# Performance work log

Measured on AMD Instinct MI355X. Metric: run time of the kernel, lower is better.

The kernel has to match this reference:

```python
import math
import jax, jax.numpy as jnp
from jax import lax

D_MODEL = 4096
BATCH = 2
SEQ = 8192
DEPTH = 2

D_MIX = D_MODEL
HEAD_DIM = 128
ATTN_GROUPS = ((128, 1), (512, 4), (2048, 16))
ATTN_HEADS_PER_GROUP = 4
ATTN_HEADS = ATTN_HEADS_PER_GROUP * len(ATTN_GROUPS)
D_ATTN = ATTN_HEADS * HEAD_DIM
ATTN_BLOCK = 128
ROPE_THETA = 500000.0
ROPE_DIM = HEAD_DIM // 4
D_SSM = 1536
SSM_HEAD_DIM = 64
SSM_HEADS = D_SSM // SSM_HEAD_DIM
SSM_GROUPS = 4
SSM_STATE = 128
SSM_CONV = 4
SSM_CHUNK = 128
D_XBC = D_SSM + 2 * SSM_GROUPS * SSM_STATE
D_SC = D_MIX - D_ATTN - D_SSM
SC_CONV = 3
D_IN = 3 * D_ATTN + D_SSM + D_XBC + SSM_HEADS + 3 * D_SC
D_FF = 4 * D_MODEL
D_PLE = 256
DN_ALPHA = (2.0 * DEPTH) ** 0.25
DN_BETA = (8.0 * DEPTH) ** -0.25
LN_EPS = 1e-5
RMS_EPS = 1e-5


def layer_norm(x, g, b):
    xf = x.astype(jnp.float32)
    mu = jnp.mean(xf, axis=-1, keepdims=True)
    var = jnp.mean(jnp.square(xf - mu), axis=-1, keepdims=True)
    return ((xf - mu) * lax.rsqrt(var + LN_EPS) * g.astype(jnp.float32) + b.astype(jnp.float32)).astype(x.dtype)


def causal_dwconv(x, w, b=None):
    k_len, ch = w.shape
    y = lax.conv_general_dilated(x, w[:, None, :].astype(x.dtype), window_strides=(1,),
                                 padding=[(k_len - 1, 0)],
                                 dimension_numbers=('NWC', 'WIO', 'NWC'),
                                 feature_group_count=ch)
    if b is not None:
        y = y + b.astype(x.dtype)
    return y


def split_projection(u):
    sizes = (D_ATTN, D_ATTN, D_ATTN, D_SSM, D_XBC, SSM_HEADS, D_SC, D_SC, D_SC)
    offs = []
    acc = 0
    for s in sizes[:-1]:
        acc += s
        offs.append(acc)
    return jnp.split(u, offs, axis=-1)


def partial_rope(x, pos):
    half = ROPE_DIM // 2
    inv_freq = ROPE_THETA ** (-jnp.arange(half, dtype=jnp.float32) / half)
    ang = pos.astype(jnp.float32)[:, None] * inv_freq[None, :]
    cos = jnp.cos(ang)[None, :, None, :]
    sin = jnp.sin(ang)[None, :, None, :]
    x1 = x[..., :half].astype(jnp.float32)
    x2 = x[..., half:ROPE_DIM].astype(jnp.float32)
    rot = jnp.concatenate([x1 * cos - x2 * sin, x2 * cos + x1 * sin], axis=-1).astype(x.dtype)
    return jnp.concatenate([rot, x[..., ROPE_DIM:]], axis=-1)


def dilated_window_attention(q, k, v, window, dilation):
    bsz, s_len, n_h, d_h = q.shape
    n_back = window // dilation
    blk = ATTN_BLOCK
    assert n_back <= blk
    span = dilation * blk
    s_pad = -(-s_len // span) * span
    sub_len = s_pad // dilation
    n_blk = sub_len // blk

    def to_blocks(t):
        t = jnp.pad(t, ((0, 0), (0, s_pad - s_len), (0, 0), (0, 0)))
        t = t.reshape(bsz, sub_len, dilation, n_h, d_h).swapaxes(1, 2)
        return t.reshape(bsz, dilation, n_blk, blk, n_h, d_h)

    def with_prev(t):
        prev = jnp.pad(t, ((0, 0), (0, 0), (1, 0), (0, 0), (0, 0), (0, 0)))[:, :, :-1]
        return jnp.concatenate([prev, t], axis=3)

    qb = to_blocks(q)
    kb = with_prev(to_blocks(k))
    vb = with_prev(to_blocks(v))
    scores = jnp.einsum('brnqhd,brnkhd->brnhqk', qb, kb,
                        preferred_element_type=jnp.float32) * (d_h ** -0.5)
    qi = jnp.arange(blk)[:, None]
    ki = jnp.arange(2 * blk)[None, :]
    dist = blk + qi - ki
    first = jnp.arange(n_blk)[:, None, None] == 0
    valid = (dist >= 0) & (dist <= n_back) & ~(first & (ki < blk))
    scores = jnp.where(valid[None, None, :, None], scores, -jnp.inf)
    m = jnp.max(scores, axis=-1, keepdims=True)
    w = jnp.exp(scores - m)
    den = jnp.sum(w, axis=-1, keepdims=True)
    o = jnp.einsum('brnhqk,brnkhd->brnqhd', w, vb.astype(jnp.float32)) / jnp.swapaxes(den, 3, 4)
    lse = jnp.swapaxes((m + jnp.log(den))[..., 0], 3, 4)

    def from_blocks(t):
        rest = t.shape[4:]
        t = t.reshape(bsz, dilation, sub_len, *rest).swapaxes(1, 2)
        return t.reshape(bsz, s_pad, *rest)[:, :s_len]

    return from_blocks(o).astype(q.dtype), from_blocks(lse)


def dilated_attention_mixer(q, k, v, pos):
    bsz, s_len, _ = q.shape
    q = partial_rope(q.reshape(bsz, s_len, ATTN_HEADS, HEAD_DIM), pos)
    k = partial_rope(k.reshape(bsz, s_len, ATTN_HEADS, HEAD_DIM), pos)
    v = v.reshape(bsz, s_len, ATTN_HEADS, HEAD_DIM)
    outs, lses = [], []
    for g, (window, dil) in enumerate(ATTN_GROUPS):
        hs = slice(g * ATTN_HEADS_PER_GROUP, (g + 1) * ATTN_HEADS_PER_GROUP)
        o, l = dilated_window_attention(q[:, :, hs], k[:, :, hs], v[:, :, hs], window, dil)
        outs.append(o)
        lses.append(l)
    mix_w = jax.nn.softmax(jnp.stack(lses, axis=2), axis=2)
    o = jnp.stack(outs, axis=2).astype(jnp.float32) * mix_w[..., None]
    return o.reshape(bsz, s_len, D_ATTN).astype(q.dtype)


def ssd_chunked(x, dt, a, b_in, c_in):
    bsz, s_len, n_h, hd = x.shape
    n_g, n_s = b_in.shape[2], b_in.shape[3]
    hpg = n_h // n_g
    q_len = SSM_CHUNK
    n_c = s_len // q_len
    xdt = (x.astype(jnp.float32) * dt[..., None]).reshape(bsz, n_c, q_len, n_g, hpg, hd)
    adt = (dt * a).reshape(bsz, n_c, q_len, n_g, hpg)
    bc = b_in.astype(jnp.float32).reshape(bsz, n_c, q_len, n_g, n_s)
    cc = c_in.astype(jnp.float32).reshape(bsz, n_c, q_len, n_g, n_s)
    a_cs = jnp.cumsum(adt, axis=2)
    seg = a_cs[:, :, :, None] - a_cs[:, :, None, :]
    causal = jnp.tril(jnp.ones((q_len, q_len), dtype=bool))[:, :, None, None]
    decay = jnp.exp(jnp.where(causal, seg, -jnp.inf))
    cb = jnp.einsum('bclgn,bcsgn->bclsg', cc, bc)
    y_diag = jnp.einsum('bclsg,bclsgj,bcsgjp->bclgjp', cb, decay, xdt)
    decay_to_end = jnp.exp(a_cs[:, :, -1:] - a_cs)
    states = jnp.einsum('bcsgn,bcsgj,bcsgjp->bcgjpn', bc, decay_to_end, xdt)
    chunk_decay = jnp.exp(a_cs[:, :, -1])

    def step(h, inp):
        st, dec = inp
        return h * dec[..., None, None] + st, h

    h0 = jnp.zeros((bsz, n_g, hpg, hd, n_s), jnp.float32)
    _, prev = lax.scan(step, h0, (states.swapaxes(0, 1), chunk_decay.swapaxes(0, 1)))
    prev = prev.swapaxes(0, 1)
    y_off = jnp.einsum('bclgn,bcgjpn,bclgj->bclgjp', cc, prev, jnp.exp(a_cs))
    return (y_diag + y_off).reshape(bsz, s_len, n_h, hd)


def ssd_mixer(z, xbc, dt_raw, conv_w, conv_b, dt_bias, a_log, d_skip, norm_w):
    bsz, s_len, _ = z.shape
    xbc = jax.nn.silu(causal_dwconv(xbc, conv_w, conv_b))
    xs, bs, cs = jnp.split(xbc, [D_SSM, D_SSM + SSM_GROUPS * SSM_STATE], axis=-1)
    xs = xs.reshape(bsz, s_len, SSM_HEADS, SSM_HEAD_DIM)
    bs = bs.reshape(bsz, s_len, SSM_GROUPS, SSM_STATE)
    cs = cs.reshape(bsz, s_len, SSM_GROUPS, SSM_STATE)
    dt = jax.nn.softplus(dt_raw.astype(jnp.float32) + dt_bias.astype(jnp.float32))
    a = -jnp.exp(a_log.astype(jnp.float32))
    y = ssd_chunked(xs, dt, a, bs, cs) + d_skip.astype(jnp.float32)[:, None] * xs.astype(jnp.float32)
    y = y.reshape(bsz, s_len, D_SSM) * jax.nn.silu(z.astype(jnp.float32))
    yg = y.reshape(bsz, s_len, SSM_GROUPS, D_SSM // SSM_GROUPS)
    yg = yg * lax.rsqrt(jnp.mean(jnp.square(yg), axis=-1, keepdims=True) + RMS_EPS)
    return (yg.reshape(bsz, s_len, D_SSM) * norm_w.astype(jnp.float32)).astype(z.dtype)


def short_conv_mixer(b_gate, c_gate, h, conv_w):
    return b_gate * causal_dwconv(c_gate * h, conv_w)


def setup_inputs(seed: int = 0) -> dict:
    key = jax.random.key(seed)
    ks = jax.random.split(key, 24)
    f32 = jnp.float32
    nrm = lambda k, shape, scale: jax.random.normal(k, shape, f32) * scale
    x = nrm(ks[0], (BATCH, SEQ, D_MODEL), 1.0)
    p = nrm(ks[1], (DEPTH, BATCH, SEQ, D_PLE), 1.0)
    w_in = nrm(ks[2], (DEPTH, D_MODEL, D_IN), D_MODEL ** -0.5)
    ssm_conv_w = nrm(ks[3], (DEPTH, SSM_CONV, D_XBC), SSM_CONV ** -0.5)
    ssm_conv_b = nrm(ks[4], (DEPTH, D_XBC), 0.02)
    dt0 = jnp.exp(jax.random.uniform(ks[5], (DEPTH, SSM_HEADS), f32,
                                     minval=math.log(1e-3), maxval=math.log(1e-1)))
    ssm_dt_bias = dt0 + jnp.log(-jnp.expm1(-dt0))
    ssm_a_log = jnp.log(jax.random.uniform(ks[6], (DEPTH, SSM_HEADS), f32, minval=1.0, maxval=16.0))
    ssm_d = 1.0 + nrm(ks[7], (DEPTH, SSM_HEADS), 0.1)
    ssm_norm_w = 1.0 + nrm(ks[8], (DEPTH, D_SSM), 0.1)
    sc_conv_w = nrm(ks[9], (DEPTH, SC_CONV, D_SC), SC_CONV ** -0.5)
    w_out = nrm(ks[10], (DEPTH, D_MIX, D_MODEL), DN_BETA * D_MIX ** -0.5)
    ln1_g = 1.0 + nrm(ks[11], (DEPTH, D_MODEL), 0.05)
    ln1_b = nrm(ks[12], (DEPTH, D_MODEL), 0.02)
    w_up = nrm(ks[13], (DEPTH, D_MODEL, D_FF), D_MODEL ** -0.5)
    w_down = nrm(ks[14], (DEPTH, D_FF, D_MODEL), DN_BETA * D_FF ** -0.5)
    ln2_g = 1.0 + nrm(ks[15], (DEPTH, D_MODEL), 0.05)
    ln2_b = nrm(ks[16], (DEPTH, D_MODEL), 0.02)
    w_pe = nrm(ks[17], (DEPTH, D_PLE, D_MODEL), DN_BETA * D_PLE ** -0.5)
    w_gate = nrm(ks[18], (DEPTH, D_MODEL, D_MODEL), D_MODEL ** -0.5)
    ln3_g = 1.0 + nrm(ks[19], (DEPTH, D_MODEL), 0.05)
    ln3_b = nrm(ks[20], (DEPTH, D_MODEL), 0.02)
    return {'x': x, 'p': p, 'w_in': w_in, 'ssm_conv_w': ssm_conv_w, 'ssm_conv_b': ssm_conv_b,
            'ssm_dt_bias': ssm_dt_bias, 'ssm_a_log': ssm_a_log, 'ssm_d': ssm_d,
            'ssm_norm_w': ssm_norm_w, 'sc_conv_w': sc_conv_w, 'w_out': w_out,
# ... rest of the reference not shown
```

## Files before the change

### kernel.hip

```cpp
#ifndef EMU
#include <hip/hip_runtime.h>
#endif
#include <cstdio>
#include <cstdint>
#include <type_traits>

#ifndef CFG_BATCH
#define CFG_BATCH 2
#endif
#ifndef CFG_SEQ
#define CFG_SEQ 8192
#endif
#ifndef CFG_DM
#define CFG_DM 4096
#endif
#ifndef CFG_DFF
#define CFG_DFF 16384
#endif
#ifndef ONE_LAUNCH
#define ONE_LAUNCH 1
#endif

#ifdef EMU
#define LAS
// ... 299 lines not shown
#undef PG8_LDA
#undef PG8_LDB
#undef PG8_MMA
#undef PG8_WAIT_V
#undef PG8_WAIT_L
#undef PG8_BAR
#undef PG8_SCHED
}
}


constexpr int BATCH = CFG_BATCH, SEQ = CFG_SEQ, DM = CFG_DM, DFF = CFG_DFF, DEPTH = 2;
constexpr int M = BATCH * SEQ, NCH = SEQ / 128;
constexpr int DMIX = 4096, DPLE = 256, D_IN = 11800;
constexpr int NU = 12032;
constexpr int UQ = 0, UK = 1536, UV = 3072, UZ = 4608, UX = 6144, UB = 7680, UC = 8192, USB = 8704, USC = 9728, USH = 10752, UDT = 11776;
constexpr float LN_EPS = 1e-5f, RMS_EPS = 1e-5f, DN_ALPHA = 1.41421356237f, ATT_SCALE = 0.08838834764831845f;
static_assert(SEQ % 2048 == 0 && M % 256 == 0 && DM % 256 == 0 && DFF % 256 == 0 && DM <= DMIX, "shape");
constexpr int NQKV = 4608, NREST = NU - NQKV;
constexpr size_t WINB_OFF = (size_t)NQKV * DM;
DI int remap_u(int n) { return n < 8704 ? n : (n < 8728 ? UDT + (n - 8704) : n - 24); }

constexpr int CAT_PITCH = ATT_FP8 ? 3328 : 4096;
constexpr int CAT_SSM = ATT_FP8 ? 768 : 1536, CAT_SC = CAT_SSM + 1536;
constexpr int ATT_PITCH = ATT_FP8 ? 1536 : CAT_PITCH;
typedef pg8::bf16_t bf16;
typedef pg8::f32x4 f32x4;
typedef pg8::u32x4 u32x4;
typedef pg8::bf16x8 bf16x8;
typedef pg8::u32x2 u32x2;
typedef short s16x4 __attribute__((ext_vector_type(4)));

constexpr size_t al256(size_t x) { return (x + 255) & ~(size_t)255; }
constexpr size_t WS_CTL = 0, CTL_BYTES = 1u << 20;
constexpr size_t WS_WIN = WS_CTL + CTL_BYTES;
constexpr size_t WS_WOUT = WS_WIN + al256((size_t)NU * DM * 2);
constexpr size_t WS_WUP = WS_WOUT + al256((size_t)DM * DMIX * 2);
constexpr size_t WS_WDN = WS_WUP + al256((size_t)DFF * DM * 2);
constexpr size_t WS_WGT = WS_WDN + al256((size_t)DM * DFF * 2);
constexpr size_t WS_WPE = WS_WGT + al256((size_t)DM * DM * 2);
constexpr size_t WS_XB = WS_WPE + al256((size_t)DM * DPLE * 2);
constexpr size_t WS_XF = WS_XB + al256((size_t)M * DM * 2);
constexpr size_t WS_CAT = WS_XF + al256((size_t)M * DM * 2);
constexpr size_t WS_PB = WS_CAT + al256((size_t)M * DMIX * 2);
constexpr size_t WS_LSE = WS_PB + al256((size_t)DEPTH * M * DPLE * 2);
constexpr size_t WS_ROPE = WS_LSE + al256((size_t)M * 12 * 4);
constexpr size_t WS_CD = WS_ROPE + al256((size_t)SEQ * 32 * 4);
constexpr size_t WS_EMB = WS_CD + al256((size_t)BATCH * NCH * 24 * 4);
constexpr size_t WS_YS = WS_EMB + al256((size_t)M * DM * 2);
constexpr size_t WS_XC = WS_YS + al256((size_t)256 * 6 * 16 * 512 * 4);
constexpr size_t WS_PVB = WS_XC + al256((size_t)M * 2560 * 2);
constexpr size_t WS_X8 = WS_PVB + al256((size_t)BATCH * NCH * 24 * 8192 * 2);
constexpr size_t WS_SA = WS_X8 + al256((size_t)M * DM);
constexpr size_t WS_SW = WS_SA + al256((size_t)M * 4);
constexpr size_t WS_SWG = WS_SW + al256((size_t)DFF * 4);
constexpr size_t WS_ATT = WS_SWG + al256((size_t)DM * 4);
constexpr size_t WS_BIG = WS_ATT + al256((size_t)M * 1536 * 2);
constexpr size_t BIG_U_BYTES = al256((size_t)M * NU * 2), BIG_ST_BYTES = al256((size_t)BATCH * NCH * 24 * 64 * 128 * 4), BIG_H_BYTES = al256((size_t)M * DFF * 2);
constexpr size_t BIG_BYTES = (BIG_U_BYTES + BIG_ST_BYTES) > BIG_H_BYTES ? (BIG_U_BYTES + BIG_ST_BYTES) : BIG_H_BYTES;
constexpr size_t WS_END = WS_BIG + BIG_BYTES;

constexpr int RING_BYTES = 139264;
constexpr int MISC_OFF = RING_BYTES;
constexpr int LDS_BYTES = 147456;

DI float bf2f(unsigned short b) { return __uint_as_float(((unsigned)b) << 16); }
DI unsigned short f2bf(float f) { unsigned u = __float_as_uint(f); return (unsigned short)((u + 0x7fffu + ((u >> 16) & 1u)) >> 16); }
DI unsigned pk2(float lo, float hi) { return (unsigned)f2bf(lo) | ((unsigned)f2bf(hi) << 16); }
DI float rcp_f(float x) { return __builtin_amdgcn_rcpf(x); }
DI float silu_f(float x) { return x * rcp_f(1.f + __expf(-x)); }
DI float softplus_f(float x) { return (x > 0.f ? x : 0.f) + log1pf(__expf(-fabsf(x))); }
#ifdef EMU
DI bf16x8 tr_read2(const bf16* p_lo, const bf16* p_hi) { const emu_s16x4 a = emu_tr_read_b64(p_lo), b = emu_tr_read_b64(p_hi); return __builtin_shufflevector(a, b, 0, 1, 2, 3, 4, 5, 6, 7); }
#else
DI bf16x8 tr_read2(const LAS bf16* p_lo, const LAS bf16* p_hi) { s16x4 a, b;
    asm volatile("ds_read_b64_tr_b16 %0, %2\n\tds_read_b64_tr_b16 %1, %3\n\ts_waitcnt lgkmcnt(0)" : "=&v"(a), "=&v"(b) : "v"((unsigned)(size_t)p_lo), "v"((unsigned)(size_t)p_hi) : "memory");
    return __builtin_shufflevector(a, b, 0, 1, 2, 3, 4, 5, 6, 7); }
#endif
#ifdef EMU
DI float shfl_f(float v, int src) { return emu::shfl_idx(v, src); }
#else
DI float shfl_f(float v, int src) { return __int_as_float(__builtin_amdgcn_ds_bpermute(src << 2, __float_as_int(v))); }
#endif
DI float wave_sum(float v, int lane) {
#pragma unroll
    for (int o = 1; o < 64; o <<= 1) v += shfl_f(v, lane ^ o);
    return v; }
DI float wave_max(float v, int lane) {
#pragma unroll
    for (int o = 1; o < 64; o <<= 1) v = fmaxf(v, shfl_f(v, lane ^ o));
    return v; }

#ifdef EMU
DI unsigned char* ld_ws(unsigned char* p) { return p; }
DI float* ld_out(float* p) { return p; }
DI int ld_grid() { return (int)gridDim.x; }
#else
DI int ld_grid() { int v; asm volatile("s_load_dword %0, %1, 0xc0\n\ts_waitcnt lgkmcnt(0)" : "=s"(v) : "s"(__builtin_amdgcn_kernarg_segment_ptr())); return v; }
DI unsigned long long karg_u64_168() { unsigned long long v; asm volatile("s_load_dwordx2 %0, %1, 0xa8\n\ts_waitcnt lgkmcnt(0)" : "=s"(v) : "s"(__builtin_amdgcn_kernarg_segment_ptr())); return v; }
DI unsigned long long karg_u64_176() { unsigned long long v; asm volatile("s_load_dwordx2 %0, %1, 0xb0\n\ts_waitcnt lgkmcnt(0)" : "=s"(v) : "s"(__builtin_amdgcn_kernarg_segment_ptr())); return v; }
DI unsigned char* ld_ws(unsigned char*) { return (unsigned char*)(GAS unsigned char*)karg_u64_176(); }
DI float* ld_out(float*) { return (float*)(GAS float*)karg_u64_168(); }
#endif
#define XB_TMO      128
#define XB_XCNT(j)  (256  + 64 * (j))
#define XB_XSUB(j)  (1280 + 64 * (j))
#define XB_XGEN(j)  (2304 + 64 * (j))
#define XB_TOP      3328
#define XB_TOPGEN   3392
#define XCD_BAR_WORDS 3456
#define XB_SPIN_CAP (1u << 18)

__device__ __forceinline__ unsigned xb_ld(unsigned* p)              { return __hip_atomic_load(p, __ATOMIC_RELAXED, __HIP_MEMORY_SCOPE_AGENT); }
__device__ __forceinline__ unsigned xb_add(unsigned* p, unsigned v) { return __hip_atomic_fetch_add(p, v, __ATOMIC_RELAXED, __HIP_MEMORY_SCOPE_AGENT); }
__device__ __forceinline__ unsigned xb_xcc_id() { return (unsigned)__builtin_amdgcn_s_getreg((3 << 11) | 20) & 0xFu; }
#define XB_SPIN(cond, bar) do { unsigned _sp = 0; while (cond) { __builtin_amdgcn_s_sleep(1); \
    if ((++_sp & 255u) == 0u) { if (xb_ld(&(bar)[XB_TMO])) break; if (_sp > XB_SPIN_CAP) { atomicAdd(&(bar)[XB_TMO], 1u); break; } } } } while (0)

struct XcdBarrier {
    unsigned* bar; unsigned x;
    volatile LAS unsigned* st;
};

__device__ __forceinline__ XcdBarrier xcd_barrier_post(unsigned* bar, volatile LAS unsigned* st) {
    XcdBarrier b; b.bar = bar; b.x = xb_xcc_id(); b.st = st;
    if (threadIdx.x == 0) (void)xb_add(&bar[XB_XCNT(b.x)], 1u);
    return b;
}
__device__ __forceinline__ void xcd_barrier_complete(unsigned* bar, unsigned x, unsigned& nloc, unsigned& nx) {
    const unsigned G = (unsigned)ld_grid();
    unsigned sum, cnt, mine, sp = 0u;
    for (;;) {
        sum = 0u; cnt = 0u; mine = 0u;
#pragma unroll
        for (unsigned j = 0; j < 16; ++j) { const unsigned c = xb_ld(&bar[XB_XCNT(j)]); sum += c; cnt += (c > 0u) ? 1u : 0u; mine = (j == x) ? c : mine; }
        if (sum == G) break;
        __builtin_amdgcn_s_sleep(1);
        if ((++sp & 255u) == 0u) { if (xb_ld(&bar[XB_TMO])) break; if (sp > XB_SPIN_CAP) { atomicAdd(&bar[XB_TMO], 1u); break; } }
    }
    nloc = mine > 0u ? mine : 1u; nx = cnt > 0u ? cnt : 1u;
}

__device__ __forceinline__ void xcd_barrier(const XcdBarrier& b) {
    WAIT_VM0();
    __syncthreads();
    if (threadIdx.x == 0) {
        unsigned* bar = b.bar;
        __builtin_amdgcn_s_waitcnt(0);
        unsigned nloc = b.st[0], nx = b.st[1];
        if (nloc == 0u) { xcd_barrier_complete(bar, b.x, nloc, nx); b.st[0] = nloc; b.st[1] = nx; }
        const unsigned old = xb_add(&bar[XB_XSUB(b.x)], 1u);
        const unsigned gen = old / nloc;
        if (old + 1u == (gen + 1u) * nloc) {
            __builtin_amdgcn_fence(__ATOMIC_RELEASE, "agent");
            WAIT_VM0();
            const unsigned og = xb_add(&bar[XB_TOP], 1u);
            const unsigned tg = og / nx;
            if (og + 1u == (tg + 1u) * nx) xb_add(&bar[XB_TOPGEN], 1u);
            else XB_SPIN(xb_ld(&bar[XB_TOPGEN]) == tg, bar);
            __builtin_amdgcn_fence(__ATOMIC_ACQUIRE, "agent");
            xb_add(&bar[XB_XGEN(b.x)], 1u);
            WAIT_VM0();
        } else {
            XB_SPIN(xb_ld(&bar[XB_XGEN(b.x)]) == gen, bar);
            __builtin_amdgcn_fence(__ATOMIC_ACQUIRE, "agent");
            WAIT_VM0();
        }
    }
    __syncthreads();
}

constexpr int PTAB_OFF = MISC_OFF + 256;
DI const float* inp(LAS unsigned char* lds, int i) { const LAS unsigned* t = (const LAS unsigned*)(lds + PTAB_OFF) + 2 * i;
    const unsigned lo = __builtin_amdgcn_readfirstlane(t[0]), hi = __builtin_amdgcn_readfirstlane(t[1]); return (const float*)(const GAS float*)(((unsigned long long)hi << 32) | (unsigned long long)lo); }
DI unsigned char* opq(unsigned char* p) { unsigned lo = __builtin_amdgcn_readfirstlane((unsigned)(size_t)p), hi = __builtin_amdgcn_readfirstlane((unsigned)((size_t)p >> 32)); OPAQUE_S(lo); OPAQUE_S(hi); return (unsigned char*)(GAS unsigned char*)(((size_t)hi << 32) | (size_t)lo); }
struct Params { const float* in[21]; float* out; unsigned char* ws; int ph_lo, ph_hi; int grid, pad; };
enum { I_X = 0, I_P, I_WIN, I_CW, I_CB, I_DTB, I_ALOG, I_SD, I_NW, I_SCW, I_WOUT, I_L1G, I_L1B, I_WUP, I_WDN, I_L2G, I_L2B, I_WPE, I_WGT, I_L3G, I_L3B };

template <bool REMAP> DI void transpose_item(const float* W, int K, int N, bf16* WT, LAS float* scr, int item, int lane, int row_off = 0, int dpitch = 0, int koff = 0) {
    const int nblk = (N + 63) / 64, kb = item / nblk, nb = item % nblk, k0 = 64 * kb, n0 = 64 * nb;
    const int r4 = lane >> 4, c4 = lane & 15, nl = n0 + 4 * c4;
    f32x4 v[16];
#pragma unroll
    for (int i = 0; i < 16; ++i) v[i] = nl < N ? NT_LOAD((const f32x4*)(W + (size_t)(k0 + 4 * i + r4) * N + nl)) : (f32x4){0.f, 0.f, 0.f, 0.f};
#pragma unroll
    for (int i = 0; i < 16; ++i) { LAS float* d = scr + (4 * i + r4) * 65 + 4 * c4; d[0] = v[i][0]; d[1] = v[i][1]; d[2] = v[i][2]; d[3] = v[i][3]; }
    WAVE_SYNC();
#pragma unroll
    for (int j = 0; j < 8; ++j) { const int chunk = lane + 64 * j, nn = chunk >> 3, kc = chunk & 7, n = n0 + nn; const LAS float* s = scr + (8 * kc) * 65 + nn;
        u32x4 o; o.x = pk2(s[0 * 65], s[1 * 65]); o.y = pk2(s[2 * 65], s[3 * 65]); o.z = pk2(s[4 * 65], s[5 * 65]); o.w = pk2(s[6 * 65], s[7 * 65]);
        if (n < N) { const int row = (REMAP ? remap_u(n) : n) - row_off; *(u32x4*)(WT + (size_t)row * (dpitch ? dpitch : K) + k0 + koff + 8 * kc) = o; } }
    WAVE_SYNC();
}
DI unsigned pk4_fp8(float a, float b, float c, float d) { int w = 0; w = __builtin_amdgcn_cvt_pk_fp8_f32(a, b, w, false); w = __builtin_amdgcn_cvt_pk_fp8_f32(c, d, w, true); return (unsigned)w; }
DI void transpose_item_fp8(const float* W, int K, int N, unsigned char* WT8, LAS float* scr, int item, int lane, int dpitch = 0) {
    const int nblk = (N + 63) / 64, kb = item / nblk, nb = item % nblk, k0 = 64 * kb, n0 = 64 * nb;
    const int r4 = lane >> 4, c4 = lane & 15, nl = n0 + 4 * c4;
    f32x4 v[16];
#pragma unroll
    for (int i = 0; i < 16; ++i) v[i] = nl < N ? NT_LOAD((const f32x4*)(W + (size_t)(k0 + 4 * i + r4) * N + nl)) : (f32x4){0.f, 0.f, 0.f, 0.f};
#pragma unroll
    for (int i = 0; i < 16; ++i) { LAS float* d = scr + (4 * i + r4) * 65 + 4 * c4; d[0] = v[i][0]; d[1] = v[i][1]; d[2] = v[i][2]; d[3] = v[i][3]; }
    WAVE_SYNC();
#pragma unroll
    for (int j = 0; j < 4; ++j) { const int chunk = lane + 64 * j, nn = chunk >> 2, kc = chunk & 3, n = n0 + nn; const LAS float* s = scr + (16 * kc) * 65 + nn;
        u32x4 o;
#pragma unroll
        for (int e = 0; e < 4; ++e) o[e] = pk4_fp8(s[(4 * e) * 65] * 64.f, s[(4 * e + 1) * 65] * 64.f, s[(4 * e + 2) * 65] * 64.f, s[(4 * e + 3) * 65] * 64.f);
        if (n < N) *(u32x4*)(WT8 + (size_t)n * (dpitch ? dpitch : K) + k0 + 16 * kc) = o; }
    WAVE_SYNC();
}
DI void upq_strips(const float* W, int K, int N, signed char* WT8, float* sw_out, LAS unsigned char* lds, int BID, int GSZ, int wave, int lane) {
    LAS float* scr = (LAS float*)(lds + wave * 16640); LAS float* cmx = (LAS float*)(lds + 8 * 16640); LAS float* inv = cmx + 8 * 64;
    const int r4 = lane >> 4, c4 = lane & 15, ntile = K / 64;
    for (int s = BID; s < N / 64; s += GSZ) { const int n0 = 64 * s;
        f32x4 mx = {0.f, 0.f, 0.f, 0.f};
        for (int kb = wave; kb < ntile; kb += 8) {
#pragma unroll
            for (int i = 0; i < 16; ++i) { const f32x4 v = *(const f32x4*)(W + (size_t)(64 * kb + 4 * i + r4) * N + n0 + 4 * c4);
#pragma unroll
                for (int e = 0; e < 4; ++e) mx[e] = fmaxf(mx[e], fabsf(v[e])); } }
#pragma unroll
        for (int e = 0; e < 4; ++e) { mx[e] = fmaxf(mx[e], shfl_f(mx[e], lane ^ 16)); mx[e] = fmaxf(mx[e], shfl_f(mx[e], lane ^ 32)); }
        if (r4 == 0) { cmx[wave * 64 + 4 * c4] = mx[0]; cmx[wave * 64 + 4 * c4 + 1] = mx[1]; cmx[wave * 64 + 4 * c4 + 2] = mx[2]; cmx[wave * 64 + 4 * c4 + 3] = mx[3]; }
        __syncthreads();
        if (wave == 0) { float m = 0.f;
#pragma unroll
            for (int w = 0; w < 8; ++w) m = fmaxf(m, cmx[w * 64 + lane]);
            m = fmaxf(m, 1e-30f); inv[lane] = 127.f / m; sw_out[n0 + lane] = m * (1.f / 127.f); }
        __syncthreads();
        for (int kb = wave; kb < ntile; kb += 8) { const int k0 = 64 * kb;
            f32x4 v[16];
#pragma unroll
            for (int i = 0; i < 16; ++i) v[i] = *(const f32x4*)(W + (size_t)(k0 + 4 * i + r4) * N + n0 + 4 * c4);
#pragma unroll
            for (int i = 0; i < 16; ++i) { LAS float* d = scr + (4 * i + r4) * 65 + 4 * c4; d[0] = v[i][0]; d[1] = v[i][1]; d[2] = v[i][2]; d[3] = v[i][3]; }
            WAVE_SYNC();
#pragma unroll
            for (int j = 0; j < 4; ++j) { const int chunk = lane + 64 * j, nn = chunk >> 2, kc = chunk & 3; const LAS float* sp = scr + (16 * kc) * 65 + nn; const float iv = inv[nn];
                u32x4 o;
#pragma unroll
                for (int e = 0; e < 4; ++e) { unsigned w = 0;
#pragma unroll
                    for (int b = 0; b < 4; ++b) w |= ((unsigned)(__float2int_rn(sp[(4 * e + b) * 65] * iv) & 0xff)) << (8 * b);
                    o[e] = w; }
                *(u32x4*)(WT8 + (size_t)(n0 + nn) * K + k0 + 16 * kc) = o; }
            WAVE_SYNC(); }
        __syncthreads();
    }
}
PHASE_FN phase_weights(unsigned char* wsarg, int L, LAS unsigned char* lds) {
    int BID = blockIdx.x, GSZ = ld_grid(); OPAQUE_S(BID); OPAQUE_S(GSZ); OPAQUE_S(lds);
    unsigned char* const WSQ = ld_ws(wsarg);
    int tid_o = threadIdx.x; OPAQUE_V(tid_o);
    const int tid = tid_o, lane = tid & 63, wave = __builtin_amdgcn_readfirstlane(tid >> 6);
    LAS float* scr = (LAS float*)(lds + wave * 16640);
    const int gw = BID * 8 + wave, NGW = GSZ * 8;
    unsigned char* ws = WSQ;
    const float* win = inp(lds, I_WIN) + (size_t)L * DM * D_IN; const float* wout = inp(lds, I_WOUT) + (size_t)L * DMIX * DM; const float* wup = inp(lds, I_WUP) + (size_t)L * DM * DFF;
    const float* wdn = inp(lds, I_WDN) + (size_t)L * DFF * DM; const float* wgt = inp(lds, I_WGT) + (size_t)L * DM * DM; const float* wpe = inp(lds, I_WPE) + (size_t)L * DPLE * DM;
    constexpr int I_1 = (DM / 64) * ((D_IN + 63) / 64), I_2 = (DMIX / 64) * (DM / 64), I_3 = (DM / 64) * (DFF / 64), I_4 = (DFF / 64) * (DM / 64), I_5 = (DM / 64) * (DM / 64), I_6 = (DPLE / 64) * (DM / 64);
    static_assert(8 * 16640 + 8 * 64 * 4 + 256 <= RING_BYTES && D_IN % 4 == 0 && DM % 64 == 0 && DFF % 64 == 0, "weights phase tiles");
    constexpr int NIT = I_1 + I_2 + I_3 + I_4 + I_5 + I_6;
    for (int it = gw; it < NIT; it += NGW) {
        int r = it;
        if (r < I_1) { if (QKV_FP8) { if (r % ((D_IN + 63) / 64) < NQKV / 64) transpose_item_fp8(win, DM, D_IN, ws + WS_WIN, scr, r, lane); else transpose_item<true>(win, DM, D_IN, (bf16*)(ws + WS_WIN + WINB_OFF), scr, r, lane, NQKV); }
                       else transpose_item<true>(win, DM, D_IN, (bf16*)(ws + WS_WIN), scr, r, lane); continue; } r -= I_1;
        if (r < I_2) { if (ATT_FP8) { if (r / (DM / 64) < 1536 / 64) transpose_item_fp8(wout, DMIX, DM, ws + WS_WOUT, scr, r, lane, CAT_PITCH * 2); else transpose_item<false>(wout, DMIX, DM, (bf16*)(ws + WS_WOUT), scr, r, lane, 0, CAT_PITCH, -768); }
                       else transpose_item<false>(wout, DMIX, DM, (bf16*)(ws + WS_WOUT), scr, r, lane); continue; } r -= I_2;
        if (r < I_3) { if (!((UP_INT8 >> L) & 1)) transpose_item<false>(wup, DM, DFF, (bf16*)(ws + WS_WUP), scr, r, lane); continue; } r -= I_3;
        if (r < I_4) { transpose_item<false>(wdn, DFF, DM, (bf16*)(ws + WS_WDN), scr, r, lane); continue; } r -= I_4;
        if (r < I_5) { if (GATE_INT8) {} else if (GATE_FP8) transpose_item_fp8(wgt, DM, DM, ws + WS_WGT, scr, r, lane); else transpose_item<false>(wgt, DM, DM, (bf16*)(ws + WS_WGT), scr, r, lane); continue; } r -= I_5;
        transpose_item<false>(wpe, DPLE, DM, (bf16*)(ws + WS_WPE), scr, r, lane);
    }
    if ((UP_INT8 >> L) & 1) { __syncthreads(); upq_strips(wup, DM, DFF, (signed char*)(ws + WS_WUP), (float*)(ws + WS_SW), lds, BID, GSZ, wave, lane); }
    if (GATE_INT8) { __syncthreads(); upq_strips(wgt, DM, DM, (signed char*)(ws + WS_WGT), (float*)(ws + WS_SWG), lds, (BID + GSZ / 2) % GSZ, GSZ, wave, lane); }
    const size_t gt = (size_t)BID * 512 + tid, GT = (size_t)GSZ * 512;
    if (L == 0) {
        { u32x4* z = QKV_FP8 ? (u32x4*)((bf16*)(ws + WS_WIN + WINB_OFF) + (size_t)(D_IN - NQKV) * DM) : (u32x4*)((bf16*)(ws + WS_WIN) + (size_t)D_IN * DM); const size_t n16 = (size_t)(NU - D_IN) * DM / 8; for (size_t i = gt; i < n16; i += GT) z[i] = (u32x4){0u, 0u, 0u, 0u}; }
        { const f32x4* x4 = (const f32x4*)inp(lds, I_X); u32x2* o = (u32x2*)(ws + WS_XB); unsigned* o8 = (unsigned*)(ws + WS_X8); for (size_t i = gt; i < (size_t)M * DM / 4; i += GT) { const f32x4 v = x4[i]; u32x2 w; w.x = pk2(v[0], v[1]); w.y = pk2(v[2], v[3]); o[i] = w; if (QKV_FP8) o8[i] = pk4_fp8(v[0], v[1], v[2], v[3]); } }
        { const f32x4* p4 = (const f32x4*)inp(lds, I_P); u32x2* o = (u32x2*)(ws + WS_PB); for (size_t i = gt; i < (size_t)DEPTH * M * DPLE / 4; i += GT) { const f32x4 v = p4[i]; u32x2 w; w.x = pk2(v[0], v[1]); w.y = pk2(v[2], v[3]); o[i] = w; } }
        { float* rt = (float*)(ws + WS_ROPE); for (size_t i = gt; i < (size_t)SEQ * 16; i += GT) { const int pos = (int)(i >> 4), k = (int)(i & 15);
            const float inv = exp2f(-(float)k * (18.931568569324174f / 16.0f)); const float ang = (float)pos * inv; rt[pos * 32 + k] = cosf(ang); rt[pos * 32 + 16 + k] = sinf(ang); } }
    }
}

PHASE_FN phase_rope(unsigned char* wsarg, LAS unsigned char* lds) {
    int BID = blockIdx.x, GSZ = ld_grid(); OPAQUE_S(BID); OPAQUE_S(GSZ); OPAQUE_S(lds);
    unsigned char* const WSQ = ld_ws(wsarg);
    bf16* U = (bf16*)(WSQ + WS_BIG); const float* rt = (const float*)(WSQ + WS_ROPE);
    int tid_o = threadIdx.x; OPAQUE_V(tid_o);
    const size_t gt = (size_t)BID * 512 + tid_o, GT = (size_t)GSZ * 512;
    for (size_t i = gt; i < (size_t)M * 24; i += GT) {
        const int m = (int)(i / 24), hh = (int)(i % 24), pos = m % SEQ;
        bf16* p = U + (size_t)m * NU + (hh < 12 ? UQ + hh * 128 : UK + (hh - 12) * 128);
        const float* cs = rt + pos * 32;
#pragma unroll
        for (int h2 = 0; h2 < 2; ++h2) { u32x4 a = *(u32x4*)(p + 8 * h2), bq = *(u32x4*)(p + 16 + 8 * h2);
#pragma unroll
            for (int w = 0; w < 4; ++w) { const int k = h2 * 8 + w * 2; const unsigned xa = a[w], xb = bq[w];
                const float x1l = __uint_as_float(xa << 16), x1h = __uint_as_float(xa & 0xffff0000u), x2l = __uint_as_float(xb << 16), x2h = __uint_as_float(xb & 0xffff0000u);
                const float c0 = cs[k], c1 = cs[k + 1], s0 = cs[16 + k], s1 = cs[16 + k + 1];
                a[w] = pk2(x1l * c0 - x2l * s0, x1h * c1 - x2h * s1); bq[w] = pk2(x2l * c0 + x1l * s0, x2h * c1 + x1h * s1); }
            *(u32x4*)(p + 8 * h2) = a; *(u32x4*)(p + 16 + 8 * h2) = bq; }
    }
}

PHASE_FN phase_attn_naive(unsigned char* wsarg, LAS unsigned char* lds) {
    int BID = blockIdx.x, GSZ = ld_grid(); OPAQUE_S(BID); OPAQUE_S(GSZ); OPAQUE_S(lds);
    unsigned char* const WSQ = ld_ws(wsarg);
    int tid_o = threadIdx.x; OPAQUE_V(tid_o);
    const int tid = tid_o, lane = tid & 63, wave = __builtin_amdgcn_readfirstlane(tid >> 6);
    LAS float* qs = (LAS float*)(lds + wave * 2048); LAS float* ps = qs + 128;
    const bf16* U = (const bf16*)(WSQ + WS_BIG); bf16* AO = (bf16*)(WSQ + (ATT_FP8 ? WS_ATT : WS_CAT)); float* LSE = (float*)(WSQ + WS_LSE);
    const int gw = BID * 8 + wave, NGW = GSZ * 8;
    for (int it = gw; it < M * 12; it += NGW) {
        const int head = it % 12, m = it / 12, t = m % SEQ, g = head >> 2, d = g == 0 ? 1 : (g == 1 ? 4 : 16);
        { const unsigned qq = *(const unsigned*)(U + (size_t)m * NU + UQ + head * 128 + 2 * lane); qs[2 * lane] = __uint_as_float(qq << 16) * ATT_SCALE; qs[2 * lane + 1] = __uint_as_float(qq & 0xffff0000u) * ATT_SCALE; }
        WAVE_SYNC();
        float sc[3];
#pragma unroll
        for (int r = 0; r < 3; ++r) { const int j = lane + 64 * r; const bool ok = (j <= 128) && (t - j * d >= 0); float s = -INFINITY;
            if (ok) { const bf16* kr = U + (size_t)(m - j * d) * NU + UK + head * 128; s = 0.f;
                for (int c = 0; c < 16; ++c) { const u32x4 kv = *(const u32x4*)(kr + 8 * c);
#pragma unroll
                    for (int w = 0; w < 4; ++w) s += qs[8 * c + 2 * w] * __uint_as_float(kv[w] << 16) + qs[8 * c + 2 * w + 1] * __uint_as_float(kv[w] & 0xffff0000u); } }
            sc[r] = s; }
        const float mx = wave_max(fmaxf(fmaxf(sc[0], sc[1]), sc[2]), lane);
        float psum = 0.f;
#pragma unroll
        for (int r = 0; r < 3; ++r) { const int j = lane + 64 * r; const float p = (sc[r] == -INFINITY) ? 0.f : __expf(sc[r] - mx); psum += p; if (j <= 128) ps[j] = p; }
        const float den = wave_sum(psum, lane);
        WAVE_SYNC();
        float a0 = 0.f, a1 = 0.f;
        for (int j = 0; j <= 128; ++j) { if (t - j * d < 0) break; const float pj = ps[j]; const unsigned vv = *(const unsigned*)(U + (size_t)(m - j * d) * NU + UV + head * 128 + 2 * lane);
            a0 += pj * __uint_as_float(vv << 16); a1 += pj * __uint_as_float(vv & 0xffff0000u); }
        const float inv = 1.f / den;
        *(unsigned*)(AO + (size_t)m * ATT_PITCH + head * 128 + 2 * lane) = pk2(a0 * inv, a1 * inv);
        if (lane == 0) LSE[(size_t)m * 12 + head] = mx + __logf(den);
        WAVE_SYNC();
    }
}

constexpr int AK_STRIDE = 136, AV_STRIDE = 264;
constexpr int AL_K = 0, AL_V = 256 * AK_STRIDE * 2, AL_END = AL_V + 128 * AV_STRIDE * 2;
PHASE_FN phase_attn_mfma(unsigned char* wsarg, LAS unsigned char* lds) {
    int BID = blockIdx.x, GSZ = ld_grid(); OPAQUE_S(BID); OPAQUE_S(GSZ); OPAQUE_S(lds);
    unsigned char* const WSQ = ld_ws(wsarg);
    int tid_o = threadIdx.x; OPAQUE_V(tid_o);
    const int tid = tid_o, lane = tid & 63, wave = tid >> 6, li = lane & 15, q = lane >> 4;
    const bf16* U = (const bf16*)(WSQ + WS_BIG); bf16* AO = (bf16*)(WSQ + (ATT_FP8 ? WS_ATT : WS_CAT)); float* LSE = (float*)(WSQ + WS_LSE);
    LAS bf16* KS = (LAS bf16*)(lds + AL_K); LAS bf16* VT = (LAS bf16*)(lds + AL_V);
    constexpr int UPH = SEQ / 128, NUNITS = BATCH * 12 * UPH;
    const int per = (NUNITS + (int)GSZ - 1) / (int)GSZ;
    const int u_lo = (int)BID * per, u_hi = (u_lo + per < NUNITS) ? u_lo + per : NUNITS;
    for (int uid = u_lo; uid < u_hi; ++uid) {
        const int idx = uid % UPH, bh = uid / UPH, head = bh % 12, b = bh / 12, g = head >> 2, dsh = 2 * g, d = 1 << dsh;
        const int nblk = UPH >> dsh, r = idx / nblk, n = idx % nblk, u0 = 128 * n;
        const size_t rowbase = (size_t)b * SEQ + r;
// ... 351 lines not shown
                for (int k = 0; k < 8; ++k) { v[j][k] = y[k]; ymax = fmaxf(ymax, fabsf(y[k])); } } }
        }
        if (q8) {
            ymax = wave_max(ymax, lane); if (lane == 0) RS[16 + pair * 2 + half] = ymax;
            __syncthreads();
            const float rmx = fmaxf(fmaxf(RS[16 + pair * 2], RS[16 + pair * 2 + 1]), 1e-30f), iv = 127.f / rmx;
            if (live) {
#pragma unroll
                for (int j = 0; j < NJ; ++j) { const size_t o = (size_t)m * DM + (size_t)((half * NJ + j) * 64 + lane) * 8; u32x2 w8;
                    unsigned a = 0, b = 0;
#pragma unroll
                    for (int k = 0; k < 4; ++k) { a |= ((unsigned)(__float2int_rn(v[j][k] * iv) & 0xff)) << (8 * k); b |= ((unsigned)(__float2int_rn(v[j][4 + k] * iv) & 0xff)) << (8 * k); }
                    w8.x = a; w8.y = b; *(u32x2*)(WSQ + WS_X8 + o) = w8; }
                if (half == 0 && lane == 0) ((float*)(WSQ + WS_SA))[m] = rmx * (1.f / 127.f); }
        }
    }
    __syncthreads();
}

constexpr int PH_PER_LAYER = 13, N_PHASES = DEPTH * PH_PER_LAYER;
#ifndef REP_G3
#define REP_G3 1
#endif
#ifndef REP_G4
#define REP_G4 1
#endif
#ifndef REP_SCAN
#define REP_SCAN 1
#endif
#ifndef REP_MISC
#define REP_MISC 1
#endif
#ifndef REP_BAR
#define REP_BAR 1
#endif
#ifndef GEMM_ALIGN
#define GEMM_ALIGN true
#endif
#ifndef GEMM_SP2
#define GEMM_SP2 true
#endif
#ifndef REP_GEMM
#define REP_GEMM 1
#endif
#ifndef ATTN_NAIVE
#define ATTN_NAIVE 0
#endif
#ifndef REP_W
#define REP_W 1
#endif
#ifndef REP_LN
#define REP_LN 1
#endif
#ifndef REP_ATT
#define REP_ATT 1
#endif
#ifndef REP_SSD1
#define REP_SSD1 1
#endif
#ifndef REP_SSD3
#define REP_SSD3 1
#endif
#ifndef REP_SC
#define REP_SC 1
#endif
#ifndef PHASE_MASK
#define PHASE_MASK 0x1fff
#endif
#if ONE_LAUNCH && !defined(EMU)
#define IN(k) ((PHASE_MASK >> (((k) % PH_PER_LAYER))) & 1)
#define SEAM(k) do { if ((k) + 1 < N_PHASES) { XcdBarrier b_; b_.bar = (unsigned*)(ld_ws(P.ws) + WS_CTL) + 4096; b_.x = xb_xcc_id(); b_.st = (volatile LAS unsigned*)(lds + MISC_OFF) + 8; for (int rb_ = 0; rb_ < REP_BAR; ++rb_) xcd_barrier(b_); } } while (0)
#else
#define IN(k) (((PHASE_MASK >> (((k) % PH_PER_LAYER))) & 1) && P.ph_lo <= (k) && (k) < P.ph_hi)
#define SEAM(k) do { if (IN(k) && IN((k) + 1)) { XcdBarrier b_; b_.bar = (unsigned*)(ld_ws(P.ws) + WS_CTL) + 4096; b_.x = xb_xcc_id(); b_.st = (volatile LAS unsigned*)(lds + MISC_OFF) + 8; xcd_barrier(b_); } } while (0)
#endif
template <int L> DI void layer_program(const Params& P, LAS unsigned char* lds) {
    {
        constexpr int pb = L * PH_PER_LAYER;
#define WSP unsigned char* const ws = ld_ws(P.ws); (void)ws
#define GEMM_PHASE(EPI, A_, B_, N_, K_, ...) GEMM_PHASE_R(0, 0, EPI, A_, B_, N_, K_, __VA_ARGS__)
#define GEMM_PHASE_X(F8_, EPI, A_, B_, N_, K_, ...) GEMM_PHASE_R(F8_, 0, EPI, A_, B_, N_, K_, __VA_ARGS__)
#define GEMM_PHASE_R(F8_, ROT_, EPI, A_, B_, N_, K_, ...) do { pg8::Gemm g{(const bf16*)(A_), (const bf16*)(B_), M, (N_), (K_)}; int bid_ = blockIdx.x, gsz_ = ld_grid(); if (ROT_) bid_ = (bid_ + gsz_ / 2) % gsz_; OPAQUE_S(bid_); OPAQUE_S(gsz_); auto lds_ = lds; OPAQUE_S(lds_); pg8::StaticOrder S; S.init(M, (N_), gsz_, bid_); \
            EPI E{__VA_ARGS__}; for (int rep = 0; rep < REP_GEMM; ++rep) pg8::gemm_phase<EPI, pg8::StaticOrder, GEMM_ALIGN, GEMM_SP2, F8_>(lds_, g, S, E); } while (0)
        if (IN(pb + 0)) for (int rep = 0; rep < REP_W; ++rep) phase_weights(P.ws, L, lds);
        SEAM(pb + 0);
        if (IN(pb + 1)) { WSP;
            if (QKV_FP8) { GEMM_PHASE_X(1, pg8::EpiBf16<2>, ws + WS_X8, ws + WS_WIN, NQKV, DM / 2, (bf16*)(ws + WS_BIG), NU);
                           GEMM_PHASE_R(0, 1, pg8::EpiBf16<0>, ws + WS_XB, ws + WS_WIN + WINB_OFF, NREST, DM, (bf16*)(ws + WS_BIG) + NQKV, NU); }
            else GEMM_PHASE(pg8::EpiBf16<0>, ws + WS_XB, ws + WS_WIN, NU, DM, (bf16*)(ws + WS_BIG), NU); }
        SEAM(pb + 1);
        if (IN(pb + 2)) { phase_rope(P.ws, lds); for (int rm_ = 0; rm_ < REP_MISC; ++rm_) { phase_conv(P.ws, L, lds); WSP; GEMM_PHASE(pg8::EpiBf16<0>, (const bf16*)(ws + WS_PB) + (size_t)L * M * DPLE, ws + WS_WPE, DM, DPLE, (bf16*)(ws + WS_EMB), DM); } }
        SEAM(pb + 2);
        if (IN(pb + 3)) { for (int rep = 0; rep < REP_SSD1; ++rep) phase_ssd_states(P.ws, L, lds); for (int rep = 0; rep < REP_ATT; ++rep) { if (ATTN_NAIVE) phase_attn_naive(P.ws, lds); else phase_attn_mfma(P.ws, lds); } for (int rep = 0; rep < REP_SC; ++rep) phase_shortconv(P.ws, L, lds); }
        SEAM(pb + 3);
        if (IN(pb + 4)) { for (int rs_ = 0; rs_ < REP_SCAN; ++rs_) phase_ssd_scan(P.ws, rs_ + 1 < REP_SCAN); phase_attn_mix(P.ws); }
        SEAM(pb + 4);
        if (IN(pb + 5)) for (int rep = 0; rep < REP_SSD3; ++rep) phase_ssd_out(P.ws, L, lds);
        SEAM(pb + 5);
        if (IN(pb + 6)) { WSP; if (ATT_FP8) GEMM_PHASE_X(3, pg8::EpiBf16<0>, ws + WS_CAT, ws + WS_WOUT, DM, CAT_PITCH, (bf16*)(ws + WS_XF), DM);
            else GEMM_PHASE(pg8::EpiBf16<0>, ws + WS_CAT, ws + WS_WOUT, DM, DMIX, (bf16*)(ws + WS_XF), DM); }
        SEAM(pb + 6);
        if (IN(pb + 7)) for (int rep = 0; rep < REP_LN; ++rep) phase_resln<false>(P.ws, P.out, L, 0, lds, rep + 1 < REP_LN);
        SEAM(pb + 7);
        if (IN(pb + 8)) for (int r3_ = 0; r3_ < REP_G3; ++r3_) { WSP; if constexpr ((UP_INT8 >> L) & 1) GEMM_PHASE_X(2, pg8::EpiI8<1>, ws + WS_X8, ws + WS_WUP, DFF, DM / 2, (bf16*)(ws + WS_BIG), DFF, (const float*)(ws + WS_SA), (const float*)(ws + WS_SW));
            else GEMM_PHASE(pg8::EpiBf16<1>, ws + WS_XB, ws + WS_WUP, DFF, DM, (bf16*)(ws + WS_BIG), DFF); }
        SEAM(pb + 8);
        if (IN(pb + 9)) for (int r4_ = 0; r4_ < REP_G4; ++r4_) { WSP; GEMM_PHASE(pg8::EpiBf16<0>, ws + WS_BIG, ws + WS_WDN, DM, DFF, (bf16*)(ws + WS_XF), DM); }
        SEAM(pb + 9);
        if (IN(pb + 10)) for (int rep = 0; rep < REP_LN; ++rep) phase_resln<false>(P.ws, P.out, L, 1, lds, rep + 1 < REP_LN);
        SEAM(pb + 10);
        if (IN(pb + 11)) { WSP; if (GATE_INT8) GEMM_PHASE_X(2, pg8::EpiI8<0>, ws + WS_X8, ws + WS_WGT, DM, DM / 2, (bf16*)(ws + WS_XF), DM, (const float*)(ws + WS_SA), (const float*)(ws + WS_SWG));
            else if (GATE_FP8) GEMM_PHASE_X(true, pg8::EpiBf16<2>, ws + WS_X8, ws + WS_WGT, DM, DM / 2, (bf16*)(ws + WS_XF), DM);
            else GEMM_PHASE(pg8::EpiBf16<0>, ws + WS_XB, ws + WS_WGT, DM, DM, (bf16*)(ws + WS_XF), DM); }
        SEAM(pb + 11);
        if (IN(pb + 12)) for (int rep = 0; rep < REP_LN; ++rep) phase_resln<true>(P.ws, P.out, L, 2, lds, rep + 1 < REP_LN);
        SEAM(pb + 12);
#undef WSP
#undef GEMM_PHASE
#undef GEMM_PHASE_X
#undef GEMM_PHASE_R
    }
}
#undef IN
#undef SEAM

__global__ void __launch_bounds__(512, 2) hymba_fwd(Params P) {
#ifdef EMU
    unsigned char* lds = emu::lds_base();
#else
    extern __shared__ __attribute__((aligned(16))) unsigned char lds_raw[];
    LAS unsigned char* lds = (LAS unsigned char*)lds_raw;
#endif
    volatile LAS unsigned* MISC = (volatile LAS unsigned*)(lds + MISC_OFF);
    for (int u = threadIdx.x; u < 64; u += 512) MISC[u] = 0u;
    { LAS unsigned long long* pt = (LAS unsigned long long*)(lds + PTAB_OFF);
#pragma unroll
      for (int i = 0; i < 21; ++i) if (threadIdx.x == i) pt[i] = (unsigned long long)(size_t)P.in[i]; }
    __syncthreads();
    if ((P.ph_hi - P.ph_lo) > 1) (void)xcd_barrier_post((unsigned*)(P.ws + WS_CTL) + 4096, MISC + 8);
    layer_program<0>(P, lds);
    layer_program<1>(P, lds);
    static_assert(DEPTH == 2, "layer_program instantiations");

}

extern "C" void kernel_launch(void* const* d_in, const int* in_sizes, int n_in, void* d_out, int out_size, void* d_ws, size_t ws_size, hipStream_t stream) {
    static int grid = 0;
    if (grid == 0) {
        if (n_in != 21 || ws_size < WS_END) { fprintf(stderr, "kernel_launch: expected 21 inputs and >= %zu bytes of workspace; got %d inputs, %zu bytes\n", (size_t)WS_END, n_in, ws_size); grid = -1; return; }
        int dev = 0, cus = 0, per_cu = 0;
        if (hipGetDevice(&dev) != hipSuccess || hipDeviceGetAttribute(&cus, hipDeviceAttributeMultiprocessorCount, dev) != hipSuccess) { grid = -1; return; }
        if (hipFuncSetAttribute((const void*)hymba_fwd, hipFuncAttributeMaxDynamicSharedMemorySize, LDS_BYTES) != hipSuccess) { fprintf(stderr, "kernel_launch: hipFuncSetAttribute failed\n"); grid = -1; return; }
        if (hipOccupancyMaxActiveBlocksPerMultiprocessor(&per_cu, (const void*)hymba_fwd, 512, LDS_BYTES) != hipSuccess || per_cu < 1) fprintf(stderr, "kernel_launch: occupancy query reports %d\n", per_cu);
        (void)hipGetLastError();
        grid = cus;
    }
    if (grid < 0) return;
    (void)in_sizes; (void)out_size;
    hipMemsetAsync((char*)d_ws + WS_CTL, 0, CTL_BYTES, stream);
    Params p{};
    for (int i = 0; i < 21; ++i) p.in[i] = (const float*)d_in[i];
    p.out = (float*)d_out; p.ws = (unsigned char*)d_ws; p.grid = grid; p.pad = 0;
#if ONE_LAUNCH
    p.ph_lo = 0; p.ph_hi = N_PHASES;
    hipLaunchKernelGGL(hymba_fwd, dim3(grid), dim3(512), LDS_BYTES, stream, p);
#else
    for (int k = 0; k < N_PHASES; ++k) { p.ph_lo = k; p.ph_hi = k + 1; hipLaunchKernelGGL(hymba_fwd, dim3(grid), dim3(512), LDS_BYTES, stream, p); }
// ... 3 lines not shown
```

Baseline: 10.54 ms.

## Run int8 weight quantization first, then dynamically schedule transpose items via atomics

The weight-preparation phase now runs the int8 quantization strips for W_up and W_gate before the generic transpose loop. The transpose loop pulls work in batches of 16 items from an atomic counter instead of using a static strided assignment, so blocks that finish their strips early can take more items. The strip code also issues two k-tiles of loads per iteration for the absmax pass and prefetches the next tile in the quantize pass to hide global-load latency. This adds atomic traffic, needs per-layer and per-rep counters that must start at zero, and raises register pressure.

```diff
diff --git a/kernel.hip b/kernel.hip
--- a/kernel.hip
+++ b/kernel.hip
@@ -405,6 +405,11 @@
 #else
 DI float shfl_f(float v, int src) { return __int_as_float(__builtin_amdgcn_ds_bpermute(src << 2, __float_as_int(v))); }
 #endif
+#ifdef EMU
+DI int bcast_lane0(int v) { return emu::shfl_idx(v, 0); }
+#else
+DI int bcast_lane0(int v) { return __builtin_amdgcn_readfirstlane(v); }
+#endif
 DI float wave_sum(float v, int lane) {
 #pragma unroll
     for (int o = 1; o < 64; o <<= 1) v += shfl_f(v, lane ^ o);
@@ -538,11 +543,14 @@
     const int r4 = lane >> 4, c4 = lane & 15, ntile = K / 64;
     for (int s = BID; s < N / 64; s += GSZ) { const int n0 = 64 * s;
         f32x4 mx = {0.f, 0.f, 0.f, 0.f};
-        for (int kb = wave; kb < ntile; kb += 8) {
-#pragma unroll
-            for (int i = 0; i < 16; ++i) { const f32x4 v = *(const f32x4*)(W + (size_t)(64 * kb + 4 * i + r4) * N + n0 + 4 * c4);
-#pragma unroll
-                for (int e = 0; e < 4; ++e) mx[e] = fmaxf(mx[e], fabsf(v[e])); } }
+        for (int kb = wave; kb < ntile; kb += 16) {
+            f32x4 v[2][16]; const bool two = kb + 8 < ntile;
+#pragma unroll
+            for (int i = 0; i < 16; ++i) { v[0][i] = *(const f32x4*)(W + (size_t)(64 * kb + 4 * i + r4) * N + n0 + 4 * c4); v[1][i] = two ? *(const f32x4*)(W + (size_t)(64 * (kb + 8) + 4 * i + r4) * N + n0 + 4 * c4) : (f32x4){0.f, 0.f, 0.f, 0.f}; }
+#pragma unroll
+            for (int i = 0; i < 16; ++i)
+#pragma unroll
+                for (int e = 0; e < 4; ++e) mx[e] = fmaxf(mx[e], fmaxf(fabsf(v[0][i][e]), fabsf(v[1][i][e]))); }
 #pragma unroll
         for (int e = 0; e < 4; ++e) { mx[e] = fmaxf(mx[e], shfl_f(mx[e], lane ^ 16)); mx[e] = fmaxf(mx[e], shfl_f(mx[e], lane ^ 32)); }
         if (r4 == 0) { cmx[wave * 64 + 4 * c4] = mx[0]; cmx[wave * 64 + 4 * c4 + 1] = mx[1]; cmx[wave * 64 + 4 * c4 + 2] = mx[2]; cmx[wave * 64 + 4 * c4 + 3] = mx[3]; }
@@ -552,12 +560,15 @@
             for (int w = 0; w < 8; ++w) m = fmaxf(m, cmx[w * 64 + lane]);
             m = fmaxf(m, 1e-30f); inv[lane] = 127.f / m; sw_out[n0 + lane] = m * (1.f / 127.f); }
         __syncthreads();
+        f32x4 v[16];
+#pragma unroll
+        for (int i = 0; i < 16; ++i) v[i] = *(const f32x4*)(W + (size_t)(64 * wave + 4 * i + r4) * N + n0 + 4 * c4);
         for (int kb = wave; kb < ntile; kb += 8) { const int k0 = 64 * kb;
-            f32x4 v[16];
-#pragma unroll
-            for (int i = 0; i < 16; ++i) v[i] = *(const f32x4*)(W + (size_t)(k0 + 4 * i + r4) * N + n0 + 4 * c4);
 #pragma unroll
             for (int i = 0; i < 16; ++i) { LAS float* d = scr + (4 * i + r4) * 65 + 4 * c4; d[0] = v[i][0]; d[1] = v[i][1]; d[2] = v[i][2]; d[3] = v[i][3]; }
+            if (kb + 8 < ntile) {
+#pragma unroll
+                for (int i = 0; i < 16; ++i) v[i] = *(const f32x4*)(W + (size_t)(k0 + 512 + 4 * i + r4) * N + n0 + 4 * c4); }
             WAVE_SYNC();
 #pragma unroll
             for (int j = 0; j < 4; ++j) { const int chunk = lane + 64 * j, nn = chunk >> 2, kc = chunk & 3; const LAS float* sp = scr + (16 * kc) * 65 + nn; const float iv = inv[nn];
@@ -572,7 +583,7 @@
         __syncthreads();
     }
 }
-PHASE_FN phase_weights(unsigned char* wsarg, int L, LAS unsigned char* lds) {
+PHASE_FN phase_weights(unsigned char* wsarg, int L, LAS unsigned char* lds, int qsel = 0) {
     int BID = blockIdx.x, GSZ = ld_grid(); OPAQUE_S(BID); OPAQUE_S(GSZ); OPAQUE_S(lds);
     unsigned char* const WSQ = ld_ws(wsarg);
     int tid_o = threadIdx.x; OPAQUE_V(tid_o);
@@ -585,7 +596,12 @@
     constexpr int I_1 = (DM / 64) * ((D_IN + 63) / 64), I_2 = (DMIX / 64) * (DM / 64), I_3 = (DM / 64) * (DFF / 64), I_4 = (DFF / 64) * (DM / 64), I_5 = (DM / 64) * (DM / 64), I_6 = (DPLE / 64) * (DM / 64);
     static_assert(8 * 16640 + 8 * 64 * 4 + 256 <= RING_BYTES && D_IN % 4 == 0 && DM % 64 == 0 && DFF % 64 == 0, "weights phase tiles");
     constexpr int NIT = I_1 + I_2 + I_3 + I_4 + I_5 + I_6;
-    for (int it = gw; it < NIT; it += NGW) {
+    if ((UP_INT8 >> L) & 1) upq_strips(wup, DM, DFF, (signed char*)(ws + WS_WUP), (float*)(ws + WS_SW), lds, BID, GSZ, wave, lane);
+    if (GATE_INT8) upq_strips(wgt, DM, DM, (signed char*)(ws + WS_WGT), (float*)(ws + WS_SWG), lds, (BID + GSZ / 2) % GSZ, GSZ, wave, lane);
+    unsigned* qctr = (unsigned*)(ws + WS_CTL) + 12288 + 64 * (2 * L + (int)(qsel & 1)); (void)gw; (void)NGW;
+    for (;;) { unsigned c0 = 0; if (lane == 0) c0 = __hip_atomic_fetch_add(qctr, 16u, __ATOMIC_RELAXED, __HIP_MEMORY_SCOPE_AGENT);
+      c0 = (unsigned)bcast_lane0((int)c0); if (c0 >= (unsigned)NIT) break;
+      for (int it = (int)c0; it < (int)c0 + 16 && it < NIT; ++it) {
         int r = it;
         if (r < I_1) { if (QKV_FP8) { if (r % ((D_IN + 63) / 64) < NQKV / 64) transpose_item_fp8(win, DM, D_IN, ws + WS_WIN, scr, r, lane); else transpose_item<true>(win, DM, D_IN, (bf16*)(ws + WS_WIN + WINB_OFF), scr, r, lane, NQKV); }
                        else transpose_item<true>(win, DM, D_IN, (bf16*)(ws + WS_WIN), scr, r, lane); continue; } r -= I_1;
@@ -595,9 +611,7 @@
         if (r < I_4) { transpose_item<false>(wdn, DFF, DM, (bf16*)(ws + WS_WDN), scr, r, lane); continue; } r -= I_4;
         if (r < I_5) { if (GATE_INT8) {} else if (GATE_FP8) transpose_item_fp8(wgt, DM, DM, ws + WS_WGT, scr, r, lane); else transpose_item<false>(wgt, DM, DM, (bf16*)(ws + WS_WGT), scr, r, lane); continue; } r -= I_5;
         transpose_item<false>(wpe, DPLE, DM, (bf16*)(ws + WS_WPE), scr, r, lane);
-    }
-    if ((UP_INT8 >> L) & 1) { __syncthreads(); upq_strips(wup, DM, DFF, (signed char*)(ws + WS_WUP), (float*)(ws + WS_SW), lds, BID, GSZ, wave, lane); }
-    if (GATE_INT8) { __syncthreads(); upq_strips(wgt, DM, DM, (signed char*)(ws + WS_WGT), (float*)(ws + WS_SWG), lds, (BID + GSZ / 2) % GSZ, GSZ, wave, lane); }
+      } }
     const size_t gt = (size_t)BID * 512 + tid, GT = (size_t)GSZ * 512;
     if (L == 0) {
         { u32x4* z = QKV_FP8 ? (u32x4*)((bf16*)(ws + WS_WIN + WINB_OFF) + (size_t)(D_IN - NQKV) * DM) : (u32x4*)((bf16*)(ws + WS_WIN) + (size_t)D_IN * DM); const size_t n16 = (size_t)(NU - D_IN) * DM / 8; for (size_t i = gt; i < n16; i += GT) z[i] = (u32x4){0u, 0u, 0u, 0u}; }
@@ -1115,7 +1129,7 @@
 #define GEMM_PHASE_X(F8_, EPI, A_, B_, N_, K_, ...) GEMM_PHASE_R(F8_, 0, EPI, A_, B_, N_, K_, __VA_ARGS__)
 #define GEMM_PHASE_R(F8_, ROT_, EPI, A_, B_, N_, K_, ...) do { pg8::Gemm g{(const bf16*)(A_), (const bf16*)(B_), M, (N_), (K_)}; int bid_ = blockIdx.x, gsz_ = ld_grid(); if (ROT_) bid_ = (bid_ + gsz_ / 2) % gsz_; OPAQUE_S(bid_); OPAQUE_S(gsz_); auto lds_ = lds; OPAQUE_S(lds_); pg8::StaticOrder S; S.init(M, (N_), gsz_, bid_); \
             EPI E{__VA_ARGS__}; for (int rep = 0; rep < REP_GEMM; ++rep) pg8::gemm_phase<EPI, pg8::StaticOrder, GEMM_ALIGN, GEMM_SP2, F8_>(lds_, g, S, E); } while (0)
-        if (IN(pb + 0)) for (int rep = 0; rep < REP_W; ++rep) phase_weights(P.ws, L, lds);
+        if (IN(pb + 0)) for (int rep = 0; rep < REP_W; ++rep) phase_weights(P.ws, L, lds, rep);
         SEAM(pb + 0);
         if (IN(pb + 1)) { WSP;
             if (QKV_FP8) { GEMM_PHASE_X(1, pg8::EpiBf16<2>, ws + WS_X8, ws + WS_WIN, NQKV, DM / 2, (bf16*)(ws + WS_BIG), NU);
```

Result: no change. 10.48 ms (-0.5%).
